# Kernel tuning notes

Hardware: AMD Instinct MI355X
Metric: run time of the kernel (lower is better)

## Reference

```python
import jax, jax.numpy as jnp
from jax import lax
import numpy as np

D_MODEL = 2048
BATCH = 4
SEQ = 4096
DEPTH = 4

GRID_W = 64
CTX_LEN = 256
MLA_HEADS = 8
MLA_Q_LORA = 512
MLA_KV_LORA = 256
MLA_NOPE = 128
MLA_ROPE = 64
MLA_V = 128
NA_HEADS = 16
NA_HEAD_DIM = 64
NA_WIN_ROWS = 8
NA_WIN_COLS = 16
LRU_WIDTH = 1024
LRU_BLOCKS = 16
LRU_BLOCK = LRU_WIDTH // LRU_BLOCKS
LRU_C = 8.0
CONV_WIDTH = 4
N_BRANCH = 3
BRANCH_W = 1024
ROPE_BASE = 10000.0
EPS = 1e-6
Q_BLOCK = 128
N_MIX = MLA_Q_LORA + MLA_KV_LORA + MLA_ROPE + 3 * NA_HEADS * NA_HEAD_DIM + LRU_WIDTH
N_GATE = N_BRANCH * BRANCH_W + N_BRANCH * D_MODEL
N_IN = N_MIX + N_GATE


def rms_norm(x, g):
    x32 = x.astype(jnp.float32)
    y = x32 * lax.rsqrt(jnp.mean(x32 * x32, axis=-1, keepdims=True) + EPS)
    return (y * g.astype(jnp.float32)).astype(x.dtype)


def rope_half(x, ang):
    n = x.shape[-1] // 2
    x1, x2 = x[..., :n], x[..., n:]
    cos = jnp.cos(ang).astype(x.dtype)
    sin = jnp.sin(ang).astype(x.dtype)
    return jnp.concatenate([x1 * cos - x2 * sin, x1 * sin + x2 * cos], axis=-1)


def axial_rope_angles(n_tokens, dim):
    t = jnp.arange(n_tokens)
    row = (t // GRID_W).astype(jnp.float32)
    col = (t % GRID_W).astype(jnp.float32)
    half = dim // 2
    inv = 1.0 / (ROPE_BASE ** (jnp.arange(0, half, 2, dtype=jnp.float32) / half))
    return row[:, None] * inv, col[:, None] * inv


def axial_rope(x, ang_row, ang_col):
    half = x.shape[-1] // 2
    return jnp.concatenate([rope_half(x[..., :half], ang_row), rope_half(x[..., half:], ang_col)], axis=-1)


def mla_branch(p_q, p_kv, p_kr, n_ctx, q_norm_g, kv_norm_g, w_uq, w_ukv, need_ctx):
    B, T, _ = p_q.shape
    S = T - n_ctx
    q = (rms_norm(p_q, q_norm_g) @ w_uq).reshape(B, T, MLA_HEADS, MLA_NOPE + MLA_ROPE)
    kv = (rms_norm(p_kv, kv_norm_g) @ w_ukv).reshape(B, T, MLA_HEADS, MLA_NOPE + MLA_V)
    q_nope, q_rope = q[..., :MLA_NOPE], q[..., MLA_NOPE:]
    k_nope, v = kv[..., :MLA_NOPE], kv[..., MLA_NOPE:]
    ang_r, ang_c = axial_rope_angles(S, MLA_ROPE)
    k_rope = jnp.concatenate([p_kr[:, :n_ctx], axial_rope(p_kr[:, n_ctx:], ang_r, ang_c)], axis=1)
    q_rope_lat = axial_rope(q_rope[:, n_ctx:], ang_r[:, None], ang_c[:, None])
    scale = (MLA_NOPE + MLA_ROPE) ** -0.5

    def attend(qn, qr, kn, kr, vv):
        s = jnp.einsum('bqhd,bkhd->bhqk', qn, kn) + jnp.einsum('bqhr,bkr->bhqk', qr, kr)
        p = jax.nn.softmax(s.astype(jnp.float32) * scale, axis=-1).astype(vv.dtype)
        return jnp.einsum('bhqk,bkhv->bqhv', p, vv)

    n_blk = S // Q_BLOCK
    qn_blk = q_nope[:, n_ctx:].reshape(B, n_blk, Q_BLOCK, MLA_HEADS, MLA_NOPE).transpose(1, 0, 2, 3, 4)
    qr_blk = q_rope_lat.reshape(B, n_blk, Q_BLOCK, MLA_HEADS, MLA_ROPE).transpose(1, 0, 2, 3, 4)
    o = lax.map(lambda qb: attend(qb[0], qb[1], k_nope, k_rope, v), (qn_blk, qr_blk))
    o_lat = o.transpose(1, 0, 2, 3, 4).reshape(B, S, MLA_HEADS * MLA_V)
    o_ctx = None
    if need_ctx:
        o_ctx = attend(q_nope[:, :n_ctx], q_rope[:, :n_ctx], k_nope[:, :n_ctx],
                       k_rope[:, :n_ctx], v[:, :n_ctx]).reshape(B, n_ctx, MLA_HEADS * MLA_V)
    return o_lat, o_ctx


def na_branch(p_q, p_k, p_v, n_ctx, rel_bias, need_ctx):
    B, T, _ = p_q.shape
    S = T - n_ctx
    rows = S // GRID_W
    kr = min(NA_WIN_ROWS, rows)
    kc = NA_WIN_COLS
    H, d = NA_HEADS, NA_HEAD_DIM
    q = p_q.reshape(B, T, H, d)
    k = p_k.reshape(B, T, H, d)
    v = p_v.reshape(B, T, H, d)
    q_ctx, k_ctx, v_ctx = q[:, :n_ctx], k[:, :n_ctx], v[:, :n_ctx]
    q_grid = q[:, n_ctx:].reshape(B, rows, GRID_W, H, d)
    k_grid = k[:, n_ctx:].reshape(B, rows, GRID_W, H, d)
    v_grid = v[:, n_ctx:].reshape(B, rows, GRID_W, H, d)
    cols = np.arange(GRID_W)
    col_start = np.clip(cols - kc // 2, 0, GRID_W - kc)
    col_idx = col_start[:, None] + np.arange(kc)[None, :]
    dc_idx = col_idx - cols[:, None] + (NA_WIN_COLS - 1)
    bias_c = rel_bias[:, :, dc_idx]
    scale = d ** -0.5

    def row_step(i):
        r0 = jnp.clip(i - kr // 2, 0, rows - kr)
        q_row = lax.dynamic_index_in_dim(q_grid, i, axis=1, keepdims=False)
        k_rows = lax.dynamic_slice_in_dim(k_grid, r0, kr, axis=1)
        v_rows = lax.dynamic_slice_in_dim(v_grid, r0, kr, axis=1)
        k_win = k_rows[:, :, col_idx]
        v_win = v_rows[:, :, col_idx]
        dr_idx = r0 + jnp.arange(kr) - i + (NA_WIN_ROWS - 1)
        bias = jnp.take(bias_c, dr_idx, axis=1).transpose(0, 2, 1, 3)
        s_loc = (jnp.einsum('bjhd,brjchd->bhjrc', q_row, k_win).astype(jnp.float32) * scale
                 + bias.astype(jnp.float32)[None])
        s_loc = s_loc.reshape(B, H, GRID_W, kr * kc)
        s_ctx = jnp.einsum('bjhd,bkhd->bhjk', q_row, k_ctx).astype(jnp.float32) * scale
        p = jax.nn.softmax(jnp.concatenate([s_loc, s_ctx], axis=-1), axis=-1).astype(v.dtype)
        p_loc = p[..., :kr * kc].reshape(B, H, GRID_W, kr, kc)
        p_ctx = p[..., kr * kc:]
        return (jnp.einsum('bhjrc,brjchd->bjhd', p_loc, v_win)
                + jnp.einsum('bhjk,bkhd->bjhd', p_ctx, v_ctx))

    o = lax.map(row_step, jnp.arange(rows))
    o_lat = o.transpose(1, 0, 2, 3, 4).reshape(B, S, H * d)
    o_ctx = None
    if need_ctx:
        s = jnp.einsum('bqhd,bkhd->bhqk', q_ctx, k_ctx).astype(jnp.float32) * scale
        p = jax.nn.softmax(s, axis=-1).astype(v.dtype)
        o_ctx = jnp.einsum('bhqk,bkhd->bqhd', p, v_ctx).reshape(B, n_ctx, H * d)
    return o_lat, o_ctx


def depthwise_conv_centred(x, w, b):
    L = x.shape[1]
    left = CONV_WIDTH // 2
    right = CONV_WIDTH - 1 - left
    xp = jnp.pad(x, ((0, 0), (left, right), (0, 0)))
    y = b
    for tap in range(CONV_WIDTH):
        y = y + xp[:, tap:tap + L] * w[tap]
    return y


def linear_combine(e1, e2):
    a1, b1 = e1
    a2, b2 = e2
    return a1 * a2, a2 * b1 + b2


def rglru_scan(x, w_gate, b_gate, lam, h0, reverse):
    B, L, W = x.shape
    x32 = x.astype(jnp.float32)
    xb = x32.reshape(B, L, LRU_BLOCKS, LRU_BLOCK)
    g = (jnp.einsum('blnk,nkj->blnj', xb, w_gate.astype(jnp.float32))
         + b_gate.astype(jnp.float32).reshape(LRU_BLOCKS, 2 * LRU_BLOCK))
    r = jax.nn.sigmoid(g[..., :LRU_BLOCK]).reshape(B, L, W)
    i_g = jax.nn.sigmoid(g[..., LRU_BLOCK:]).reshape(B, L, W)
    log_a = -LRU_C * r * jax.nn.softplus(-lam.astype(jnp.float32))
    a = jnp.exp(log_a)
    u = jnp.sqrt(jnp.maximum(-jnp.expm1(2.0 * log_a), 0.0)) * (i_g * x32)
    edge = -1 if reverse else 0
    u = u.at[:, edge].add(a[:, edge] * h0)
    _, h = lax.associative_scan(linear_combine, (a, u), reverse=reverse, axis=1)
    return h


def rglru_branch(p_x, n_ctx, conv_w, conv_b, w_gate, b_gate, lam, need_ctx):
    B = p_x.shape[0]
    xc = depthwise_conv_centred(p_x[:, :n_ctx], conv_w, conv_b)
    xl = depthwise_conv_centred(p_x[:, n_ctx:], conv_w, conv_b)
    zero = jnp.zeros((B, LRU_WIDTH), jnp.float32)
    hc_f = rglru_scan(xc, w_gate[0], b_gate[0], lam[0], zero, False)
    hc_b = rglru_scan(xc, w_gate[1], b_gate[1], lam[1], zero, True)
    hl_f = rglru_scan(xl, w_gate[0], b_gate[0], lam[0], hc_f[:, -1], False)
    hl_b = rglru_scan(xl, w_gate[1], b_gate[1], lam[1], hc_b[:, 0], True)
    o_lat = (hl_f + hl_b).astype(p_x.dtype)
    o_ctx = (hc_f + hc_b).astype(p_x.dtype) if need_ctx else None
    return o_lat, o_ctx


def merge_branches(o_a, o_b, o_c, pg, w_branch, w_out):
    B, L, _ = o_a.shape
    o = jnp.stack([o_a, o_b, o_c], axis=2)
    gp = pg[..., :N_BRANCH * BRANCH_W].reshape(B, L, N_BRANCH, BRANCH_W)
    mg = pg[..., N_BRANCH * BRANCH_W:].reshape(B, L, N_BRANCH, D_MODEL)
    y = jnp.einsum('blnw,nwd->blnd', o * jax.nn.silu(gp), w_branch)
    return jnp.sum(jax.nn.sigmoid(mg) * y, axis=2) @ w_out


def hybrid_mixer(h_lat, h_ctx, w_in, q_norm_g, kv_norm_g, w_uq, w_ukv, rel_bias,
                 conv_w, conv_b, lru_w_gate, lru_b_gate, lru_lambda, w_branch, w_out, need_ctx):
    n_ctx = h_ctx.shape[1]
    h_all = jnp.concatenate([h_ctx, h_lat], axis=1)
    p = h_all @ w_in[:, :N_MIX]
    na_w = NA_HEADS * NA_HEAD_DIM
    o0 = MLA_Q_LORA
    o1 = o0 + MLA_KV_LORA
    o2 = o1 + MLA_ROPE
    o3 = o2 + na_w
    o4 = o3 + na_w
    o5 = o4 + na_w
    p_q, p_kv, p_kr, na_q, na_k, na_v, p_x = jnp.split(p, [o0, o1, o2, o3, o4, o5], axis=-1)
    a_lat, a_ctx = mla_branch(p_q, p_kv, p_kr, n_ctx, q_norm_g, kv_norm_g, w_uq, w_ukv, need_ctx)
    b_lat, b_ctx = na_branch(na_q, na_k, na_v, n_ctx, rel_bias, need_ctx)
    c_lat, c_ctx = rglru_branch(p_x, n_ctx, conv_w, conv_b, lru_w_gate, lru_b_gate, lru_lambda, need_ctx)
    w_g = w_in[:, N_MIX:]
    y_lat = merge_branches(a_lat, b_lat, c_lat, h_lat @ w_g, w_branch, w_out)
    y_ctx = None
    if need_ctx:
        y_ctx = merge_branches(a_ctx, b_ctx, c_ctx, h_ctx @ w_g, w_branch, w_out)
    return y_lat, y_ctx


def setup_inputs(seed: int = 0) -> dict:
    key = jax.random.key(seed)
    ks = jax.random.split(key, 24)
    f32 = jnp.float32

    def nrm(k, shape, scale):
        return jax.random.normal(k, shape, f32) * scale

    u = jax.random.uniform(ks[15], (DEPTH, 2, LRU_WIDTH), f32, minval=0.9, maxval=0.999)
    a0 = u ** (1.0 / LRU_C)
    lru_lambda = jnp.log(a0) - jnp.log1p(-a0)
    return {
        "x": nrm(ks[0], (BATCH, SEQ, D_MODEL), 1.0),
        "c": nrm(ks[1], (BATCH, D_MODEL), 1.0),
        "ctx": nrm(ks[2], (BATCH, CTX_LEN, D_MODEL), 1.0),
        "c_ctx": nrm(ks[3], (D_MODEL,), 1.0),
        "ada_w": nrm(ks[4], (DEPTH, D_MODEL, 3 * D_MODEL), 0.01),
        "ada_b": nrm(ks[5], (DEPTH, 3 * D_MODEL), 0.02),
        "norm_g": 1.0 + nrm(ks[6], (DEPTH, D_MODEL), 0.02),
# ... rest of the reference not shown
```

## Files before the change

kernel.hip:

```cpp
#include <hip/hip_runtime.h>
#include <hip/hip_cooperative_groups.h>
#include <cstdio>
#include <cstdint>
namespace cg = cooperative_groups;

typedef unsigned short bf16_t;
typedef short bf16x8 __attribute__((ext_vector_type(8)));
typedef float f32x4 __attribute__((ext_vector_type(4)));
typedef float f32x16 __attribute__((ext_vector_type(16)));
typedef unsigned u32x4 __attribute__((ext_vector_type(4)));
typedef unsigned u32x2 __attribute__((ext_vector_type(2)));
#define LAS __attribute__((address_space(3)))

constexpr int DM = 2048, NB = 4, SEQ = 4096, NCTXT = 256, DEPTH = 4;
constexpr int NLAT = NB * SEQ, NCTX = NB * NCTXT, MROWS = NLAT + NCTX;
constexpr int NMIX = 4928, NMIXP = 5120, NGP = 3072, NMG = 6144, NINP = NMIXP + NGP + NMG, NIN = 14144;
constexpr int O_KR = 768, O_NAQ = 832, O_NAK = 1856, O_NAV = 2880, O_PX = 3904;
constexpr float EPS = 1e-6f, LOG2E = 1.4426950408889634f;
constexpr float C_MLA = 0.07216878364870322f * LOG2E;
constexpr float C_NA = 0.125f * LOG2E;
constexpr int NCHUNK = 68;

constexpr size_t al256(size_t x) { return (x + 255) / 256 * 256; }
constexpr size_t WS_WIN = 0;
// ... 199 lines not shown
                        const int col0 = (pn - 32) * 256 + bj * 128 + wc * 32 + 8 * fq;
                        f32x4 v0 = acc[ai][bj][m][0], v1 = acc[ai][bj][m][1]; EPI_FENCE(v0, v1);
#pragma unroll
                        for (int e = 0; e < 4; ++e) { v0[e] = sigmoidf_(v0[e]); v1[e] = sigmoidf_(v1[e]); }
                        *(u32x4*)(mg + (size_t)row * NMG + col0) = pack8(v0, v1);
                    }
                }
        }
    }
};
struct EpiQ {
    bf16_t* q; const float* rsq; const float* cs;
    __device__ __forceinline__ void operator()(const AccT& acc, const pg8::Unit& u, int wr, int wc, int fr, int fq) const {
        const int row0 = u.pm * 256 + wr * 64 + fr, pn = u.pn; const bool lat = u.pm < 64;
#pragma unroll
        for (int ai = 0; ai < 2; ++ai)
#pragma unroll
            for (int m = 0; m < 4; ++m) {
                __builtin_amdgcn_sched_barrier(0); const int row = row0 + ai * 128 + m * 16;
                const f32x4 r0 = *(const f32x4*)(rsq + (size_t)row * 12), r1 = *(const f32x4*)(rsq + (size_t)row * 12 + 4);
                const float ssum = ((r0[0] + r0[1]) + (r0[2] + r0[3])) + ((r1[0] + r1[1]) + (r1[2] + r1[3]));
                const float rinv = rsqrtf(ssum * (1.f / 512.f) + EPS) * C_MLA;
                const int s = row & 4095;
#pragma unroll
                for (int bj = 0; bj < 2; ++bj) {
                    const int g32 = pn * 8 + bj * 4 + wc, t6 = g32 % 6, col0 = g32 * 32 + 8 * fq;
                    f32x4 v0 = acc[ai][bj][m][0], v1 = acc[ai][bj][m][1]; EPI_FENCE(v0, v1); v0 = v0 * rinv; v1 = v1 * rinv;
                    if (t6 >= 4 && lat) {
                        const int pos = (t6 == 4) ? (s >> 6) : (s & 63);
                        const float* cp = cs + (pos * 16 + 8 * (fq & 1)) * 2;
                        const f32x4 c0 = *(const f32x4*)(cp), c1 = *(const f32x4*)(cp + 4), c2 = *(const f32x4*)(cp + 8), c3 = *(const f32x4*)(cp + 12);
                        const float cosv[8] = {c0[0], c0[2], c1[0], c1[2], c2[0], c2[2], c3[0], c3[2]};
                        const float sinv[8] = {c0[1], c0[3], c1[1], c1[3], c2[1], c2[3], c3[1], c3[3]};
                        float x[8] = {v0[0], v0[1], v0[2], v0[3], v1[0], v1[1], v1[2], v1[3]};
#pragma unroll
                        for (int e = 0; e < 8; ++e) { const float p = shx(x[e], fr + 16 * fq, 32); x[e] = (fq < 2) ? (x[e] * cosv[e] - p * sinv[e]) : (p * sinv[e] + x[e] * cosv[e]); }
                        v0 = (f32x4){x[0], x[1], x[2], x[3]}; v1 = (f32x4){x[4], x[5], x[6], x[7]};
                    }
                    *(u32x4*)(q + (size_t)row * 1536 + col0) = pack8(v0, v1);
                }
            }
    }
};
struct EpiKV {
    bf16_t* kv; const float* rsq;
    __device__ __forceinline__ void operator()(const AccT& acc, const pg8::Unit& u, int wr, int wc, int fr, int fq) const {
        const int row0 = u.pm * 256 + wr * 64 + fr, pn = u.pn;
#pragma unroll
        for (int ai = 0; ai < 2; ++ai)
#pragma unroll
            for (int m = 0; m < 4; ++m) {
                __builtin_amdgcn_sched_barrier(0); const int row = row0 + ai * 128 + m * 16;
                const f32x4 r0 = *(const f32x4*)(rsq + (size_t)row * 12 + 8);
                const float rinv = rsqrtf(((r0[0] + r0[1]) + (r0[2] + r0[3])) * (1.f / 256.f) + EPS);
#pragma unroll
                for (int bj = 0; bj < 2; ++bj) {
                    const int col0 = pn * 256 + bj * 128 + wc * 32 + 8 * fq;
                    f32x4 v0 = acc[ai][bj][m][0], v1 = acc[ai][bj][m][1]; EPI_FENCE(v0, v1);
                    *(u32x4*)(kv + (size_t)row * 2048 + col0) = pack8(v0 * rinv, v1 * rinv);
                }
            }
    }
};
struct EpiMerge {
    const bf16_t* mg; float* tmp; bf16_t* merged;
    __device__ __forceinline__ void operator()(const AccT& acc, const pg8::Unit& u, int wr, int wc, int fr, int fq) const {
        const int row0 = u.pm * 256 + wr * 64 + fr, pn = u.pn, z = u.z;
#pragma unroll
        for (int ai = 0; ai < 2; ++ai)
#pragma unroll
            for (int m = 0; m < 4; ++m) {
                __builtin_amdgcn_sched_barrier(0); const int row = row0 + ai * 128 + m * 16;
#pragma unroll
                for (int bj = 0; bj < 2; ++bj) {
                    const int col0 = pn * 256 + bj * 128 + wc * 32 + 8 * fq;
                    const u32x4 gw = *(const u32x4*)(mg + (size_t)row * NMG + z * 2048 + col0);
                    f32x4 v0 = acc[ai][bj][m][0], v1 = acc[ai][bj][m][1]; EPI_FENCE(v0, v1);
                    v0[0] *= bflo(gw.x); v0[1] *= bfhi(gw.x); v0[2] *= bflo(gw.y); v0[3] *= bfhi(gw.y);
                    v1[0] *= bflo(gw.z); v1[1] *= bfhi(gw.z); v1[2] *= bflo(gw.w); v1[3] *= bfhi(gw.w);
                    bf16_t* mp = merged + (size_t)row * 2048 + col0;
                    if (z > 0) { const u32x4 pw = *(const u32x4*)mp;
                        v0[0] += bflo(pw.x); v0[1] += bfhi(pw.x); v0[2] += bflo(pw.y); v0[3] += bfhi(pw.y); v1[0] += bflo(pw.z); v1[1] += bfhi(pw.z); v1[2] += bflo(pw.w); v1[3] += bfhi(pw.w); }
                    *(u32x4*)mp = pack8(v0, v1);
                }
            }
    }
};
struct EpiOut {
    const float* xin; const float* ctxin; float* xcur; const float* mod; int layer;
    __device__ __forceinline__ void operator()(const AccT& acc, const pg8::Unit& u, int wr, int wc, int fr, int fq) const {
        const int row0 = u.pm * 256 + wr * 64 + fr, pn = u.pn; const bool lat = u.pm < 64;
        const float* gt = mod + (size_t)(lat ? (u.pm >> 4) : 4) * 6144 + 4096;
#pragma unroll
        for (int ai = 0; ai < 2; ++ai)
#pragma unroll
            for (int m = 0; m < 4; ++m) {
                __builtin_amdgcn_sched_barrier(0); const int row = row0 + ai * 128 + m * 16;
                const float* xo = (layer == 0) ? (lat ? xin + (size_t)row * 2048 : ctxin + (size_t)(row - NLAT) * 2048) : xcur + (size_t)row * 2048;
#pragma unroll
                for (int bj = 0; bj < 2; ++bj) {
                    const int col0 = pn * 256 + bj * 128 + wc * 32 + 8 * fq;
                    f32x4 v0 = acc[ai][bj][m][0], v1 = acc[ai][bj][m][1]; EPI_FENCE(v0, v1);
                    const f32x4 g0 = *(const f32x4*)(gt + col0), g1 = *(const f32x4*)(gt + col0 + 4);
                    const f32x4 x0 = *(const f32x4*)(xo + col0), x1 = *(const f32x4*)(xo + col0 + 4);
                    *(f32x4*)(xcur + (size_t)row * 2048 + col0) = x0 + g0 * v0;
                    *(f32x4*)(xcur + (size_t)row * 2048 + col0 + 4) = x1 + g1 * v1;
                }
            }
    }
};

namespace mla {
typedef short s16x4 __attribute__((ext_vector_type(4)));
constexpr int SHM_V = 16384, SHM_K = 16384, SHM_KR = 8192;
constexpr int OFF_V = 0, OFF_K = 2 * SHM_V, OFF_KR = OFF_K + 2 * SHM_K, OFF_WS = OFF_KR + 2 * SHM_KR;
constexpr float THR2 = 8.f;
#define KSWZ(row, colB) ((row) * 256 + ((colB) ^ (((row) & 7) << 4)))
#define KRSWZ(row, colB) ((row) * 128 + ((colB) ^ (((row) & 7) << 4)))
#define SBAR() __builtin_amdgcn_sched_barrier(0)
__device__ __forceinline__ void partialSM(f32x16& p0, f32x16& p1, float& m_reg, float& mn, float& alpha) {
    float pmax = p0[0];
#pragma unroll
    for (int r = 1; r < 16; ++r) pmax = fmaxf(pmax, p0[r]);
// ... 130 lines not shown
__device__ __forceinline__ void na_item(const bf16_t* __restrict__ PMIX, const bf16_t* __restrict__ GP, bf16_t* __restrict__ O, const float* __restrict__ bias, int item, int lane, LAS unsigned char* wl) {
    const int q = lane & 31, hi = lane >> 5;
    const bool lat = item < 8192;
    int b, h, gi = 0, jh = 0, qrow;
    if (lat) { b = item >> 11; h = (item >> 7) & 15; gi = (item >> 1) & 63; jh = item & 1; qrow = b * 4096 + gi * 64 + jh * 32 + q; }
    else { const int it = item - 8192; b = it >> 7; h = (it >> 3) & 15; qrow = NLAT + b * 256 + (it & 7) * 32 + q; }
    const int j = jh * 32 + q;
    const int c0 = min(max(j - 8, 0), 48), r0 = min(max(gi - 4, 0), 56);
    const bf16_t* qp = PMIX + (size_t)qrow * NMIXP + O_NAQ + h * 64 + hi * 8;
    bf16x8 qf[4];
#pragma unroll
    for (int ks = 0; ks < 4; ++ks) qf[ks] = *reinterpret_cast<const bf16x8*>(qp + ks * 16);
    f32x16 oT0 = {}, oT1 = {}; float m = -1e30f, l = 0.f;
    const int ntiles = lat ? 24 : 8;
    const float* bh = bias + h * (15 * 31);
#define NA_TROW(t_) ((lat && (t_) < 16) ? (b * 4096 + (r0 + ((t_) >> 1)) * 64 + ((t_) & 1) * 32) : (NLAT + b * 256 + (lat ? (t_) - 16 : (t_)) * 32))
#define NA_LOAD(KF, VV, t_) do { const int kr0_ = NA_TROW(t_); const bf16_t* kp_ = PMIX + (size_t)(kr0_ + q) * NMIXP + O_NAK + h * 64 + hi * 8; \
        _Pragma("unroll") for (int ks = 0; ks < 4; ++ks) KF[ks] = *reinterpret_cast<const bf16x8*>(kp_ + ks * 16); \
        const bf16_t* vp_ = PMIX + (size_t)(kr0_ + (lane >> 1)) * NMIXP + O_NAV + h * 64 + (lane & 1) * 32; \
        _Pragma("unroll") for (int c = 0; c < 4; ++c) VV[c] = *reinterpret_cast<const u32x4*>(vp_ + c * 8); } while (0)
#define NA_TILE(KF, VV, t) do { \
        const bool local = lat && (t) < 16; const int kr = (t) >> 1, kblk = (t) & 1; \
        f32x16 p = {}; \
        _Pragma("unroll") for (int ks = 0; ks < 4; ++ks) p = __builtin_amdgcn_mfma_f32_32x32x16_bf16(KF[ks], qf[ks], p, 0, 0, 0); \
        _Pragma("unroll") for (int c = 0; c < 4; ++c) *(LAS u32x4*)(wl + (lane >> 1) * 144 + (lane & 1) * 64 + c * 16) = VV[c]; \
        if ((t) + 3 < ntiles) NA_LOAD(KF, VV, (t) + 3); \
        if (local) { \
            const float* brow = bh + (r0 + kr - gi + 7) * 31 + 15 - j; \
            _Pragma("unroll") for (int r = 0; r < 16; ++r) { const int kc = kblk * 32 + crow(r, hi); const bool valid = (kc >= c0) && (kc < c0 + 16); \
                const float bv = valid ? brow[kc] : 0.f; p[r] = valid ? fmaf(bv, LOG2E, p[r]) : -INFINITY; } \
        } \
        float tmax = p[0]; \
        _Pragma("unroll") for (int r = 1; r < 16; ++r) tmax = fmaxf(tmax, p[r]); \
        tmax = fmaxf(tmax, shx(tmax, lane, 32)); \
        const float mn = fmaxf(m, tmax), alpha = __builtin_amdgcn_exp2f(m - mn); m = mn; \
        float ps = 0.f; \
        _Pragma("unroll") for (int r = 0; r < 16; ++r) { p[r] = __builtin_amdgcn_exp2f(p[r] - mn); ps += p[r]; } \
        l = l * alpha + ps; \
        _Pragma("unroll") for (int r = 0; r < 16; ++r) { oT0[r] *= alpha; oT1[r] *= alpha; } \
        asm volatile("s_waitcnt lgkmcnt(0)" ::: "memory"); __builtin_amdgcn_wave_barrier(); \
        _Pragma("unroll") for (int ks = 0; ks < 2; ++ks) { \
            u32x4 pw; pw.x = cvt_pk(p[8 * ks + 0], p[8 * ks + 1]); pw.y = cvt_pk(p[8 * ks + 2], p[8 * ks + 3]); pw.z = cvt_pk(p[8 * ks + 4], p[8 * ks + 5]); pw.w = cvt_pk(p[8 * ks + 6], p[8 * ks + 7]); \
            const bf16x8 pf = *reinterpret_cast<bf16x8*>(&pw); \
            _Pragma("unroll") for (int db = 0; db < 2; ++db) { \
                bf16x8 vf; \
                _Pragma("unroll") for (int jj = 0; jj < 8; ++jj) { const int key = 16 * ks + 8 * (jj >> 2) + 4 * hi + (jj & 3); vf[jj] = *(const LAS short*)(wl + key * 144 + (32 * db + q) * 2); } \
                if (db == 0) oT0 = __builtin_amdgcn_mfma_f32_32x32x16_bf16(vf, pf, oT0, 0, 0, 0); \
                else oT1 = __builtin_amdgcn_mfma_f32_32x32x16_bf16(vf, pf, oT1, 0, 0, 0); \
            } \
        } \
        asm volatile("s_waitcnt lgkmcnt(0)" ::: "memory"); __builtin_amdgcn_wave_barrier(); \
    } while (0)
    bf16x8 kfa[4], kfb[4], kfc[4]; u32x4 vva[4], vvb[4], vvc[4];
    NA_LOAD(kfa, vva, 0); NA_LOAD(kfb, vvb, 1); NA_LOAD(kfc, vvc, 2);
    for (int t0 = 0; t0 < ntiles; t0 += 3) {
        NA_TILE(kfa, vva, t0);
        if (t0 + 1 < ntiles) NA_TILE(kfb, vvb, t0 + 1);
        if (t0 + 2 < ntiles) NA_TILE(kfc, vvc, t0 + 2);
    }
#undef NA_TILE
#undef NA_TROW
#undef NA_LOAD
    const float inv = __builtin_amdgcn_rcpf(l + shx(l, lane, 32));
    const size_t ob = (size_t)qrow * 3072 + 1024 + h * 64;
#pragma unroll
    for (int db = 0; db < 2; ++db)
#pragma unroll
        for (int g = 0; g < 4; ++g) {
            const int d = 32 * db + 8 * g + 4 * hi;
            const u32x2 gw = *reinterpret_cast<const u32x2*>(GP + ob + d);
            float v0, v1, v2, v3;
            if (db == 0) { v0 = oT0[4 * g]; v1 = oT0[4 * g + 1]; v2 = oT0[4 * g + 2]; v3 = oT0[4 * g + 3]; } else { v0 = oT1[4 * g]; v1 = oT1[4 * g + 1]; v2 = oT1[4 * g + 2]; v3 = oT1[4 * g + 3]; }
            u32x2 w; w.x = cvt_pk(v0 * inv * bflo(gw.x), v1 * inv * bfhi(gw.x)); w.y = cvt_pk(v2 * inv * bflo(gw.y), v3 * inv * bfhi(gw.y));
// ... 17 lines not shown
            const int chs = blk * 64 + cg8;
            cb0 = *(const f32x4*)(convb + chs); cb1 = *(const f32x4*)(convb + chs + 4);
#pragma unroll
            for (int tap = 0; tap < 4; ++tap) { cw[tap][0] = *(const f32x4*)(convw + tap * 1024 + chs); cw[tap][1] = *(const f32x4*)(convw + tap * 1024 + chs + 4); }
            const bf16_t* wt = WG + (size_t)(dir * 16 + blk) * 128 * 64;
#pragma unroll
            for (int ks = 0; ks < 4; ++ks) { br[ks] = *reinterpret_cast<const bf16x8*>(wt + (size_t)cl * 64 + 16 * ks + 8 * hi); bi[ks] = *reinterpret_cast<const bf16x8*>(wt + (size_t)(64 + cl) * 64 + 16 * ks + 8 * hi); }
            brv = bg[dir * 2048 + blk * 128 + cl]; biv = bg[dir * 2048 + blk * 128 + 64 + cl];
            const float xs = __expf(-lam[dir * 1024 + blk * 64 + cl]);
            sp = xs < 0.05f ? xs * (1.f - xs * (0.5f - xs * ((1.f / 3.f) - xs * (0.25f - xs * 0.2f)))) : __logf(1.f + xs);
        }
        const int seg0 = row0 < NLAT ? (row0 & ~4095) : (NLAT + ((row0 - NLAT) & ~255)), seg1 = seg0 + (row0 < NLAT ? 4096 : 256);
        {
            const int row = row0 + tl_s, chs = blk * 64 + cg8;
            f32x4 x0 = cb0, x1 = cb1;
#pragma unroll
            for (int tap = 0; tap < 4; ++tap) {
                const int rr = row + tap - 2;
                if (rr >= seg0 && rr < seg1) {
                    const u32x4 pv = *(const u32x4*)(PMIX + (size_t)rr * NMIXP + O_PX + chs);
                    x0 += cw[tap][0] * (f32x4){bflo(pv.x), bfhi(pv.x), bflo(pv.y), bfhi(pv.y)};
                    x1 += cw[tap][1] * (f32x4){bflo(pv.z), bfhi(pv.z), bflo(pv.w), bfhi(pv.w)};
                }
            }
            *(LAS f32x4*)(xcf + tl_s * 68 + cg8) = x0; *(LAS f32x4*)(xcf + tl_s * 68 + cg8 + 4) = x1;
            *(LAS u32x4*)(xcb + tl_s * 144 + cg8 * 2) = pack8(x0, x1);
        }
        __syncthreads();
        {
            const int ch = blk * 64 + cl;
            f32x16 accR = {}, accI = {};
#pragma unroll
            for (int ks = 0; ks < 4; ++ks) {
                const bf16x8 af = *(const LAS bf16x8*)(xcb + (32 * th + q) * 144 + (16 * ks + 8 * hi) * 2);
                accR = __builtin_amdgcn_mfma_f32_32x32x16_bf16(af, br[ks], accR, 0, 0, 0);
                accI = __builtin_amdgcn_mfma_f32_32x32x16_bf16(af, bi[ks], accI, 0, 0, 0);
            }
#pragma unroll
            for (int r = 0; r < 16; ++r) {
                const int tl = 32 * th + crow(r, hi);
                const float rg = sigmoidf_(accR[r] + brv), ig = sigmoidf_(accI[r] + biv);
                const float log_a = -8.f * rg * sp, av = __expf(log_a), ym = -2.f * log_a;
                const float om = ym < 0.1f ? ym * (1.f - ym * (0.5f - ym * ((1.f / 6.f) - ym * ((1.f / 24.f) - ym * (1.f / 120.f))))) : 1.f - __expf(-ym);
                const float u = __builtin_sqrtf(fmaxf(om, 0.f)) * (ig * xcf[tl * 68 + cl]);
                const size_t idx = ((size_t)dir * MROWS + row0 + tl) * 1024 + ch;
                LA[idx] = av; LU[idx] = u;
            }
        }
        __syncthreads();
    }
}
__device__ __forceinline__ int chunk_row0(int b, int c) { return c < 4 ? NLAT + b * 256 + c * 64 : b * 4096 + (c - 4) * 64; }
__device__ __forceinline__ void lru_pass1_item(const float* __restrict__ LA, const float* __restrict__ LU, float* __restrict__ AGG, int item) {
    const int g = item * 512 + opaque_v(threadIdx.x), ch = (g & 255) * 4, dir = (g >> 8) & 1, bc = g >> 9, c = bc % NCHUNK, b = bc / NCHUNK;
    const int row0 = chunk_row0(b, c);
    const float* ap = LA + ((size_t)dir * MROWS + row0) * 1024 + ch; const float* up = LU + ((size_t)dir * MROWS + row0) * 1024 + ch;
    f32x4 A = {1.f, 1.f, 1.f, 1.f}, H = {0.f, 0.f, 0.f, 0.f};
#pragma unroll 8
    for (int t = 0; t < 64; ++t) { const int tt = dir ? 63 - t : t; const f32x4 a = *(const f32x4*)(ap + (size_t)tt * 1024), u = *(const f32x4*)(up + (size_t)tt * 1024); A *= a; H = a * H + u; }
    float* o = AGG + (((size_t)(dir * NB + b) * NCHUNK + c) * 1024 + ch) * 2;
    *(f32x4*)o = (f32x4){A[0], H[0], A[1], H[1]}; *(f32x4*)(o + 4) = (f32x4){A[2], H[2], A[3], H[3]};
}
__device__ __forceinline__ void lru_pass3_item(const float* __restrict__ LA, const float* __restrict__ LU, const float* __restrict__ AGG, const bf16_t* __restrict__ GP, bf16_t* __restrict__ O, int item, LAS unsigned char* lds) {
    const int tid = opaque_v(threadIdx.x);
    const int cg = item & 7, bc = item >> 3, c = bc % NCHUNK, b = bc / NCHUNK, row0 = chunk_row0(b, c), ch0 = cg * 128;
    LAS float* S = (LAS float*)lds;
    LAS float* CX = (LAS float*)(lds + 131072);
    {
        f32x4 tv[16];
#pragma unroll
        for (int p = 0; p < 16; ++p) { const int e = p * 512 + tid, arr = e >> 11, rem = e & 2047, tok = rem >> 5, c4 = rem & 31;
            tv[p] = *(const f32x4*)(((arr & 1) ? LU : LA) + ((size_t)(arr >> 1) * MROWS + row0 + tok) * 1024 + ch0 + c4 * 4); }
#pragma unroll
        for (int p = 0; p < 16; ++p) { const int e = p * 512 + tid, arr = e >> 11, rem = e & 2047, tok = rem >> 5, c4 = rem & 31;
            *(LAS f32x4*)(S + (arr * 64 + tok) * 128 + c4 * 4) = tv[p]; }
    }
    const int dir = (tid >> 7) & 1, ch = tid & 127, half = tid >> 8;
    float cA = 1.f, cH = 0.f;
    {
        const float* ag = AGG + ((size_t)(dir * NB + b) * NCHUNK * 1024 + ch0 + ch) * 2;
        const int n = dir == 0 ? c : (c < 4 ? 3 - c : 4 + (NCHUNK - 1 - c));
        const int k0 = half ? (n >> 1) : 0, k1 = half ? n : (n >> 1);
#pragma unroll 8
        for (int k = k0; k < k1; ++k) { const int cc = dir == 0 ? k : ((c < 4 || k < 4) ? 3 - k : NCHUNK - 1 - (k - 4));
            const f32x2_t q_ = *(const f32x2_t*)(ag + (size_t)cc * 2048); cA *= q_[0]; cH = q_[0] * cH + q_[1]; }
    }
    if (half) { CX[(tid - 256) * 2] = cA; CX[(tid - 256) * 2 + 1] = cH; }
    __syncthreads();
    if (tid < 256) {
        float h = CX[tid * 2] * cH + CX[tid * 2 + 1];
        LAS float* sa = S + (dir * 2) * 64 * 128 + ch; LAS float* su = sa + 64 * 128;
#pragma unroll 8
        for (int t = 0; t < 64; ++t) { const int tt = dir ? 63 - t : t; h = sa[tt * 128] * h + su[tt * 128]; su[tt * 128] = h; }
    }
    __syncthreads();
#pragma unroll
    for (int p = 0; p < 4; ++p) { const int e = p * 512 + tid, tok = e >> 5, c4 = e & 31;
        const f32x4 hf = *(const LAS f32x4*)(S + (1 * 64 + tok) * 128 + c4 * 4), hb = *(const LAS f32x4*)(S + (3 * 64 + tok) * 128 + c4 * 4);
        const size_t oi = (size_t)(row0 + tok) * 3072 + 2048 + ch0 + c4 * 4; const u32x2 gw = *(const u32x2*)(GP + oi);
        u32x2 w; w.x = cvt_pk((hf[0] + hb[0]) * bflo(gw.x), (hf[1] + hb[1]) * bfhi(gw.x)); w.y = cvt_pk((hf[2] + hb[2]) * bflo(gw.y), (hf[3] + hb[3]) * bfhi(gw.y));
        *(u32x2*)(O + oi) = w; }
    __syncthreads();
}

__device__ __forceinline__ void transpose_item(const float* __restrict__ W, int ld_src, int k0, int n0src, const float* __restrict__ kscale, bf16_t* __restrict__ WT, int ldt, int n0dst, LAS float* scr, int lane) {
#pragma unroll 8
    for (int i = 0; i < 32; ++i) { const int kk = 2 * i + (lane >> 5); float v = W[(size_t)(k0 + kk) * ld_src + n0src + (lane & 31)]; if (kscale) v *= kscale[k0 + kk]; scr[kk * 33 + (lane & 31)] = v; }
    asm volatile("s_waitcnt lgkmcnt(0)" ::: "memory"); __builtin_amdgcn_wave_barrier();
    const int c = lane & 7;
#pragma unroll
    for (int jn = 0; jn < 4; ++jn) { const int n = (lane >> 3) + 8 * jn; const LAS float* s = scr + (8 * c) * 33 + n;
        u32x4 o; o.x = cvt_pk(s[0 * 33], s[1 * 33]); o.y = cvt_pk(s[2 * 33], s[3 * 33]); o.z = cvt_pk(s[4 * 33], s[5 * 33]); o.w = cvt_pk(s[6 * 33], s[7 * 33]);
        *(u32x4*)(WT + (size_t)(n0dst + n) * ldt + k0 + 8 * c) = o; }
// ... 182 lines not shown
#pragma unroll
            for (int jv = 0; jv < 8; ++jv) { const int col = 4 * (lane + 64 * jv);
                const f32x4 gg = *(const f32x4*)(norm_g + layer * DM + col), sh = *(const f32x4*)(mr + col), sc = *(const f32x4*)(mr + 2048 + col);
                const f32x4 hh = (v[jv] * rinv * gg) * (sc + 1.f) + sh;
                u32x2 w; w.x = cvt_pk(hh[0], hh[1]); w.y = cvt_pk(hh[2], hh[3]); *(u32x2*)(HB + (size_t)row * DM + col) = w; }
        } }
        XSYNC();
        {
            PHASE_IDS
            pg8::Gemm g{HB, WIN + (size_t)layer * NINP * DM, DM, DM, DM, 0, 0}; pg8::Sched S; S.init(MROWS, NINP, G, bid, 1);
            EpiIn E{PMIX, GP, MG, RSQ};
            pg8::gemm_phase<EpiIn>(lds, g, S, E);
        }
        XSYNC();
        {
            PHASE_IDS
            { pg8::Gemm g{PMIX, WUQ + (size_t)layer * 1536 * 512, NMIXP, 512, 512, 0, 0}; pg8::Sched S; S.init(MROWS, 1536, G, bid, 1);
              EpiQ E{QB, RSQ, ROPE}; pg8::gemm_phase<EpiQ>(lds, g, S, E); }
            { pg8::Gemm g{PMIX + 512, WUKV + (size_t)layer * 2048 * 256, NMIXP, 256, 256, 0, 0}; pg8::Sched S; S.init(MROWS, 2048, G, bid, 1);
              EpiKV E{KVB, RSQ}; pg8::gemm_phase<EpiKV>(lds, g, S, E); }
            for (int i = bid * 512 + tid; i < MROWS * 4; i += G * 512) {
                const int row = i >> 2, hf = (i >> 1) & 1, sub = i & 1;
                const bf16_t* src = PMIX + (size_t)row * NMIXP + O_KR + 32 * hf + 8 * sub;
                u32x4 a = *(const u32x4*)src, b2 = *(const u32x4*)(src + 16);
                if (row < NLAT) {
                    const int s = row & 4095, pos = hf ? (s & 63) : (s >> 6);
                    const float* cp = ROPE + (pos * 16 + 8 * sub) * 2;
                    float x1[8] = {bflo(a.x), bfhi(a.x), bflo(a.y), bfhi(a.y), bflo(a.z), bfhi(a.z), bflo(a.w), bfhi(a.w)};
                    float x2[8] = {bflo(b2.x), bfhi(b2.x), bflo(b2.y), bfhi(b2.y), bflo(b2.z), bfhi(b2.z), bflo(b2.w), bfhi(b2.w)};
                    float o1[8], o2[8];
#pragma unroll
                    for (int e = 0; e < 8; ++e) { const float cv = cp[2 * e], sv = cp[2 * e + 1]; o1[e] = x1[e] * cv - x2[e] * sv; o2[e] = x1[e] * sv + x2[e] * cv; }
                    a.x = cvt_pk(o1[0], o1[1]); a.y = cvt_pk(o1[2], o1[3]); a.z = cvt_pk(o1[4], o1[5]); a.w = cvt_pk(o1[6], o1[7]);
                    b2.x = cvt_pk(o2[0], o2[1]); b2.y = cvt_pk(o2[2], o2[3]); b2.z = cvt_pk(o2[4], o2[5]); b2.w = cvt_pk(o2[6], o2[7]);
                }
                bf16_t* dst = KRB + (size_t)row * 64 + 32 * hf + 8 * sub;
                *(u32x4*)dst = a; *(u32x4*)(dst + 16) = b2;
            }
            __syncthreads();
            lru_gate_phase(PMIX, WG + (size_t)layer * 32 * 128 * 64, conv_w + (size_t)layer * 4 * 1024, conv_b + (size_t)layer * 1024, b_gate + (size_t)layer * 2 * 2048, lam_in + (size_t)layer * 2 * 1024, LA, LU, bid, G, lds);
        }
        XSYNC();
        {
            PHASE_IDS
            const int nmla = 512 + (need_ctx ? 32 : 0);
            for (int u = bid; u < nmla; u += G) {
                if (u < 512) { const int b = u >> 7, h = (u >> 4) & 7, qb = u & 15;
                    mla::attn_unit(QB, KVB, KRB, GP, OB, b * 4096 + qb * 256, h, b * 4096, NLAT + b * 256, 64, 68, (char*)lds_raw); }
                else { const int b = (u - 512) >> 3, h = (u - 512) & 7;
                    mla::attn_unit(QB, KVB, KRB, GP, OB, NLAT + b * 256, h, 0, NLAT + b * 256, 0, 4, (char*)lds_raw); }
            }
            __syncthreads();
            const int nna = 8192 + (need_ctx ? 512 : 0);
            for (int it = gw; it < nna; it += NGW) na_item(PMIX, GP, OB, rel_bias + (size_t)layer * 16 * 15 * 31, it, lane, lds + wid * 4608);
            for (int it = bid; it < (NB * NCHUNK * 2 * 256) / 512; it += G) lru_pass1_item(LA, LU, AGG, it);
        }
        XSYNC();
        { PHASE_IDS
        for (int it = bid; it < NB * NCHUNK * 8; it += G) lru_pass3_item(LA, LU, AGG, GP, OB, it, lds); }
        XSYNC();
        {
            PHASE_IDS
            const int Mrows = need_ctx ? MROWS : NLAT;
            pg8::Gemm g{OB, WBR + (size_t)layer * 3 * 2048 * 1024, 3072, 1024, 1024, 1024, (size_t)2048 * 1024}; pg8::Sched S; S.init(Mrows, DM, G, bid, 3);
            EpiMerge E{MG, MTMP, HB}; pg8::gemm_phase<EpiMerge>(lds, g, S, E);
        }
        XSYNC();
        {
            PHASE_IDS
// ... 39 lines not shown
```

Measured before the change: 10.51 ms.

## Batch epilogue loads, stage NA bias in LDS, pack LRU state as bf16 pairs

Several unrelated edits land together. The GEMM epilogues (Q, KV, merge, out) now issue their global loads (rsq, gate, previous merged, residual) in batches ahead of the compute so more loads are in flight. Neighbourhood attention preloads its relative-position bias into LDS, cuts K/V prefetch depth from 3 to 2 tiles, and gets a larger per-wave LDS slice. The LRU gate phase stores 1-a and u packed as bf16 pairs in one 32-bit word instead of two fp32 arrays, which halves scan memory traffic but lowers the precision of the recurrence coefficients, and the conv taps use clamped unconditional loads.

Result: faster. 9.939 ms (-5.4%).

```diff
diff --git a/kernel.hip b/kernel.hip
--- a/kernel.hip
+++ b/kernel.hip
@@ -237,13 +237,17 @@
     __device__ __forceinline__ void operator()(const AccT& acc, const pg8::Unit& u, int wr, int wc, int fr, int fq) const {
         const int row0 = u.pm * 256 + wr * 64 + fr, pn = u.pn; const bool lat = u.pm < 64;
 #pragma unroll
-        for (int ai = 0; ai < 2; ++ai)
+        for (int ai = 0; ai < 2; ++ai) {
+          float rinv4[4];
+          { f32x4 ra[4], rb[4];
+#pragma unroll
+            for (int i = 0; i < 4; ++i) { const int row = row0 + ai * 128 + i * 16; ra[i] = *(const f32x4*)(rsq + (size_t)row * 12); rb[i] = *(const f32x4*)(rsq + (size_t)row * 12 + 4); }
+#pragma unroll
+            for (int i = 0; i < 4; ++i) rinv4[i] = rsqrtf((((ra[i][0] + ra[i][1]) + (ra[i][2] + ra[i][3])) + ((rb[i][0] + rb[i][1]) + (rb[i][2] + rb[i][3]))) * (1.f / 512.f) + EPS) * C_MLA; }
 #pragma unroll
             for (int m = 0; m < 4; ++m) {
                 __builtin_amdgcn_sched_barrier(0); const int row = row0 + ai * 128 + m * 16;
-                const f32x4 r0 = *(const f32x4*)(rsq + (size_t)row * 12), r1 = *(const f32x4*)(rsq + (size_t)row * 12 + 4);
-                const float ssum = ((r0[0] + r0[1]) + (r0[2] + r0[3])) + ((r1[0] + r1[1]) + (r1[2] + r1[3]));
-                const float rinv = rsqrtf(ssum * (1.f / 512.f) + EPS) * C_MLA;
+                const float rinv = rinv4[m];
                 const int s = row & 4095;
 #pragma unroll
                 for (int bj = 0; bj < 2; ++bj) {
@@ -263,6 +267,7 @@
                     *(u32x4*)(q + (size_t)row * 1536 + col0) = pack8(v0, v1);
                 }
             }
+        }
     }
 };
 struct EpiKV {
@@ -270,12 +275,17 @@
     __device__ __forceinline__ void operator()(const AccT& acc, const pg8::Unit& u, int wr, int wc, int fr, int fq) const {
         const int row0 = u.pm * 256 + wr * 64 + fr, pn = u.pn;
 #pragma unroll
-        for (int ai = 0; ai < 2; ++ai)
+        for (int ai = 0; ai < 2; ++ai) {
+          float rinv4[4];
+          { f32x4 ra[4];
+#pragma unroll
+            for (int i = 0; i < 4; ++i) { const int row = row0 + ai * 128 + i * 16; ra[i] = *(const f32x4*)(rsq + (size_t)row * 12 + 8); }
+#pragma unroll
+            for (int i = 0; i < 4; ++i) rinv4[i] = rsqrtf(((ra[i][0] + ra[i][1]) + (ra[i][2] + ra[i][3])) * (1.f / 256.f) + EPS); }
 #pragma unroll
             for (int m = 0; m < 4; ++m) {
                 __builtin_amdgcn_sched_barrier(0); const int row = row0 + ai * 128 + m * 16;
-                const f32x4 r0 = *(const f32x4*)(rsq + (size_t)row * 12 + 8);
-                const float rinv = rsqrtf(((r0[0] + r0[1]) + (r0[2] + r0[3])) * (1.f / 256.f) + EPS);
+                const float rinv = rinv4[m];
 #pragma unroll
                 for (int bj = 0; bj < 2; ++bj) {
                     const int col0 = pn * 256 + bj * 128 + wc * 32 + 8 * fq;
@@ -283,6 +293,7 @@
                     *(u32x4*)(kv + (size_t)row * 2048 + col0) = pack8(v0 * rinv, v1 * rinv);
                 }
             }
+        }
     }
 };
 struct EpiMerge {
@@ -290,23 +301,20 @@
     __device__ __forceinline__ void operator()(const AccT& acc, const pg8::Unit& u, int wr, int wc, int fr, int fq) const {
         const int row0 = u.pm * 256 + wr * 64 + fr, pn = u.pn, z = u.z;
 #pragma unroll
-        for (int ai = 0; ai < 2; ++ai)
-#pragma unroll
-            for (int m = 0; m < 4; ++m) {
-                __builtin_amdgcn_sched_barrier(0); const int row = row0 + ai * 128 + m * 16;
-#pragma unroll
-                for (int bj = 0; bj < 2; ++bj) {
-                    const int col0 = pn * 256 + bj * 128 + wc * 32 + 8 * fq;
-                    const u32x4 gw = *(const u32x4*)(mg + (size_t)row * NMG + z * 2048 + col0);
-                    f32x4 v0 = acc[ai][bj][m][0], v1 = acc[ai][bj][m][1]; EPI_FENCE(v0, v1);
-                    v0[0] *= bflo(gw.x); v0[1] *= bfhi(gw.x); v0[2] *= bflo(gw.y); v0[3] *= bfhi(gw.y);
-                    v1[0] *= bflo(gw.z); v1[1] *= bfhi(gw.z); v1[2] *= bflo(gw.w); v1[3] *= bfhi(gw.w);
-                    bf16_t* mp = merged + (size_t)row * 2048 + col0;
-                    if (z > 0) { const u32x4 pw = *(const u32x4*)mp;
-                        v0[0] += bflo(pw.x); v0[1] += bfhi(pw.x); v0[2] += bflo(pw.y); v0[3] += bfhi(pw.y); v1[0] += bflo(pw.z); v1[1] += bfhi(pw.z); v1[2] += bflo(pw.w); v1[3] += bfhi(pw.w); }
-                    *(u32x4*)mp = pack8(v0, v1);
-                }
-            }
+        for (int ai = 0; ai < 2; ++ai) {
+            u32x4 gw8[8], pw8[8];
+#pragma unroll
+            for (int i = 0; i < 8; ++i) { const int row = row0 + ai * 128 + (i >> 1) * 16, col0 = pn * 256 + (i & 1) * 128 + wc * 32 + 8 * fq;
+                gw8[i] = *(const u32x4*)(mg + (size_t)row * NMG + z * 2048 + col0);
+                pw8[i] = (z > 0) ? *(const u32x4*)(merged + (size_t)row * 2048 + col0) : (u32x4){0u, 0u, 0u, 0u}; }
+#pragma unroll
+            for (int i = 0; i < 8; ++i) { const int m = i >> 1, bj = i & 1; const int row = row0 + ai * 128 + m * 16, col0 = pn * 256 + bj * 128 + wc * 32 + 8 * fq;
+                f32x4 v0 = acc[ai][bj][m][0], v1 = acc[ai][bj][m][1]; EPI_FENCE(v0, v1);
+                const u32x4 gw = gw8[i], pw = pw8[i];
+                v0[0] = v0[0] * bflo(gw.x) + bflo(pw.x); v0[1] = v0[1] * bfhi(gw.x) + bfhi(pw.x); v0[2] = v0[2] * bflo(gw.y) + bflo(pw.y); v0[3] = v0[3] * bfhi(gw.y) + bfhi(pw.y);
+                v1[0] = v1[0] * bflo(gw.z) + bflo(pw.z); v1[1] = v1[1] * bfhi(gw.z) + bfhi(pw.z); v1[2] = v1[2] * bflo(gw.w) + bflo(pw.w); v1[3] = v1[3] * bfhi(gw.w) + bfhi(pw.w);
+                *(u32x4*)(merged + (size_t)row * 2048 + col0) = pack8(v0, v1); }
+        }
     }
 };
 struct EpiOut {
@@ -315,21 +323,20 @@
         const int row0 = u.pm * 256 + wr * 64 + fr, pn = u.pn; const bool lat = u.pm < 64;
         const float* gt = mod + (size_t)(lat ? (u.pm >> 4) : 4) * 6144 + 4096;
 #pragma unroll
-        for (int ai = 0; ai < 2; ++ai)
-#pragma unroll
-            for (int m = 0; m < 4; ++m) {
-                __builtin_amdgcn_sched_barrier(0); const int row = row0 + ai * 128 + m * 16;
+        for (int hq = 0; hq < 4; ++hq) {
+            const int ai = hq >> 1, m0 = (hq & 1) * 2;
+            f32x4 xa[4], xb[4];
+#pragma unroll
+            for (int i = 0; i < 4; ++i) { const int row = row0 + ai * 128 + (m0 + (i >> 1)) * 16, col0 = pn * 256 + (i & 1) * 128 + wc * 32 + 8 * fq;
                 const float* xo = (layer == 0) ? (lat ? xin + (size_t)row * 2048 : ctxin + (size_t)(row - NLAT) * 2048) : xcur + (size_t)row * 2048;
-#pragma unroll
-                for (int bj = 0; bj < 2; ++bj) {
-                    const int col0 = pn * 256 + bj * 128 + wc * 32 + 8 * fq;
-                    f32x4 v0 = acc[ai][bj][m][0], v1 = acc[ai][bj][m][1]; EPI_FENCE(v0, v1);
-                    const f32x4 g0 = *(const f32x4*)(gt + col0), g1 = *(const f32x4*)(gt + col0 + 4);
-                    const f32x4 x0 = *(const f32x4*)(xo + col0), x1 = *(const f32x4*)(xo + col0 + 4);
-                    *(f32x4*)(xcur + (size_t)row * 2048 + col0) = x0 + g0 * v0;
-                    *(f32x4*)(xcur + (size_t)row * 2048 + col0 + 4) = x1 + g1 * v1;
-                }
-            }
+                xa[i] = *(const f32x4*)(xo + col0); xb[i] = *(const f32x4*)(xo + col0 + 4); }
+#pragma unroll
+            for (int i = 0; i < 4; ++i) { const int m = m0 + (i >> 1), bj = i & 1; const int row = row0 + ai * 128 + m * 16, col0 = pn * 256 + bj * 128 + wc * 32 + 8 * fq;
+                f32x4 v0 = acc[ai][bj][m][0], v1 = acc[ai][bj][m][1]; EPI_FENCE(v0, v1);
+                const f32x4 g0 = *(const f32x4*)(gt + col0), g1 = *(const f32x4*)(gt + col0 + 4);
+                *(f32x4*)(xcur + (size_t)row * 2048 + col0) = xa[i] + g0 * v0;
+                *(f32x4*)(xcur + (size_t)row * 2048 + col0 + 4) = xb[i] + g1 * v1; }
+        }
     }
 };
 
@@ -490,6 +497,12 @@
     f32x16 oT0 = {}, oT1 = {}; float m = -1e30f, l = 0.f;
     const int ntiles = lat ? 24 : 8;
     const float* bh = bias + h * (15 * 31);
+    LAS float* lbias = (LAS float*)(wl + 4608);
+    if (lat) {
+#pragma unroll
+        for (int i = 0; i < 4; ++i) { const int e = lane * 4 + i, krr = e >> 5, dc = e & 31; lbias[e] = bh[(r0 + krr - gi + 7) * 31 + min(dc, 30)] * LOG2E; }
+        asm volatile("s_waitcnt vmcnt(0) lgkmcnt(0)" ::: "memory"); __builtin_amdgcn_wave_barrier();
+    }
 #define NA_TROW(t_) ((lat && (t_) < 16) ? (b * 4096 + (r0 + ((t_) >> 1)) * 64 + ((t_) & 1) * 32) : (NLAT + b * 256 + (lat ? (t_) - 16 : (t_)) * 32))
 #define NA_LOAD(KF, VV, t_) do { const int kr0_ = NA_TROW(t_); const bf16_t* kp_ = PMIX + (size_t)(kr0_ + q) * NMIXP + O_NAK + h * 64 + hi * 8; \
         _Pragma("unroll") for (int ks = 0; ks < 4; ++ks) KF[ks] = *reinterpret_cast<const bf16x8*>(kp_ + ks * 16); \
@@ -500,11 +513,13 @@
         f32x16 p = {}; \
         _Pragma("unroll") for (int ks = 0; ks < 4; ++ks) p = __builtin_amdgcn_mfma_f32_32x32x16_bf16(KF[ks], qf[ks], p, 0, 0, 0); \
         _Pragma("unroll") for (int c = 0; c < 4; ++c) *(LAS u32x4*)(wl + (lane >> 1) * 144 + (lane & 1) * 64 + c * 16) = VV[c]; \
-        if ((t) + 3 < ntiles) NA_LOAD(KF, VV, (t) + 3); \
+        if ((t) + 2 < ntiles) NA_LOAD(KF, VV, (t) + 2); \
         if (local) { \
-            const float* brow = bh + (r0 + kr - gi + 7) * 31 + 15 - j; \
-            _Pragma("unroll") for (int r = 0; r < 16; ++r) { const int kc = kblk * 32 + crow(r, hi); const bool valid = (kc >= c0) && (kc < c0 + 16); \
-                const float bv = valid ? brow[kc] : 0.f; p[r] = valid ? fmaf(bv, LOG2E, p[r]) : -INFINITY; } \
+            const LAS float* brow = lbias + kr * 32; \
+            _Pragma("unroll") for (int r8 = 0; r8 < 16; r8 += 4) { float bv8[4]; \
+                _Pragma("unroll") for (int r = 0; r < 4; ++r) { const int kc = kblk * 32 + crow(r8 + r, hi); bv8[r] = brow[min(max(kc - j + 15, 0), 30)]; } \
+                _Pragma("unroll") for (int r = 0; r < 4; ++r) asm volatile("" : "+v"(bv8[r]));     \
+                _Pragma("unroll") for (int r = 0; r < 4; ++r) { const int kc = kblk * 32 + crow(r8 + r, hi); const bool valid = (kc >= c0) && (kc < c0 + 16); p[r8 + r] = valid ? p[r8 + r] + bv8[r] : -INFINITY; } } \
         } \
         float tmax = p[0]; \
         _Pragma("unroll") for (int r = 1; r < 16; ++r) tmax = fmaxf(tmax, p[r]); \
@@ -527,12 +542,11 @@
         } \
         asm volatile("s_waitcnt lgkmcnt(0)" ::: "memory"); __builtin_amdgcn_wave_barrier(); \
     } while (0)
-    bf16x8 kfa[4], kfb[4], kfc[4]; u32x4 vva[4], vvb[4], vvc[4];
-    NA_LOAD(kfa, vva, 0); NA_LOAD(kfb, vvb, 1); NA_LOAD(kfc, vvc, 2);
-    for (int t0 = 0; t0 < ntiles; t0 += 3) {
+    bf16x8 kfa[4], kfb[4]; u32x4 vva[4], vvb[4];
+    NA_LOAD(kfa, vva, 0); NA_LOAD(kfb, vvb, 1);
+    for (int t0 = 0; t0 < ntiles; t0 += 2) {
         NA_TILE(kfa, vva, t0);
-        if (t0 + 1 < ntiles) NA_TILE(kfb, vvb, t0 + 1);
-        if (t0 + 2 < ntiles) NA_TILE(kfc, vvc, t0 + 2);
+        NA_TILE(kfb, vvb, t0 + 1);
     }
 #undef NA_TILE
 #undef NA_TROW
@@ -580,14 +594,14 @@
         {
             const int row = row0 + tl_s, chs = blk * 64 + cg8;
             f32x4 x0 = cb0, x1 = cb1;
+            u32x4 pv4[4];
+#pragma unroll
+            for (int tap = 0; tap < 4; ++tap) { const int rr = min(max(row + tap - 2, seg0), seg1 - 1); pv4[tap] = *(const u32x4*)(PMIX + (size_t)rr * NMIXP + O_PX + chs); }
 #pragma unroll
             for (int tap = 0; tap < 4; ++tap) {
-                const int rr = row + tap - 2;
-                if (rr >= seg0 && rr < seg1) {
-                    const u32x4 pv = *(const u32x4*)(PMIX + (size_t)rr * NMIXP + O_PX + chs);
-                    x0 += cw[tap][0] * (f32x4){bflo(pv.x), bfhi(pv.x), bflo(pv.y), bfhi(pv.y)};
-                    x1 += cw[tap][1] * (f32x4){bflo(pv.z), bfhi(pv.z), bflo(pv.w), bfhi(pv.w)};
-                }
+                const int rr = row + tap - 2; const float ok = (rr >= seg0 && rr < seg1) ? 1.f : 0.f; const u32x4 pv = pv4[tap];
+                x0 += (cw[tap][0] * ok) * (f32x4){bflo(pv.x), bfhi(pv.x), bflo(pv.y), bfhi(pv.y)};
+                x1 += (cw[tap][1] * ok) * (f32x4){bflo(pv.z), bfhi(pv.z), bflo(pv.w), bfhi(pv.w)};
             }
             *(LAS f32x4*)(xcf + tl_s * 68 + cg8) = x0; *(LAS f32x4*)(xcf + tl_s * 68 + cg8 + 4) = x1;
             *(LAS u32x4*)(xcb + tl_s * 144 + cg8 * 2) = pack8(x0, x1);
@@ -606,11 +620,12 @@
             for (int r = 0; r < 16; ++r) {
                 const int tl = 32 * th + crow(r, hi);
                 const float rg = sigmoidf_(accR[r] + brv), ig = sigmoidf_(accI[r] + biv);
-                const float log_a = -8.f * rg * sp, av = __expf(log_a), ym = -2.f * log_a;
+                const float log_a = -8.f * rg * sp, ym = -2.f * log_a, y1 = -log_a;
                 const float om = ym < 0.1f ? ym * (1.f - ym * (0.5f - ym * ((1.f / 6.f) - ym * ((1.f / 24.f) - ym * (1.f / 120.f))))) : 1.f - __expf(-ym);
+                const float oma = y1 < 0.1f ? y1 * (1.f - y1 * (0.5f - y1 * ((1.f / 6.f) - y1 * ((1.f / 24.f) - y1 * (1.f / 120.f))))) : 1.f - __expf(-y1);
                 const float u = __builtin_sqrtf(fmaxf(om, 0.f)) * (ig * xcf[tl * 68 + cl]);
                 const size_t idx = ((size_t)dir * MROWS + row0 + tl) * 1024 + ch;
-                LA[idx] = av; LU[idx] = u;
+                ((unsigned*)LA)[idx] = cvt_pk(oma, u);
             }
         }
         __syncthreads();
@@ -620,26 +635,27 @@
 __device__ __forceinline__ void lru_pass1_item(const float* __restrict__ LA, const float* __restrict__ LU, float* __restrict__ AGG, int item) {
     const int g = item * 512 + opaque_v(threadIdx.x), ch = (g & 255) * 4, dir = (g >> 8) & 1, bc = g >> 9, c = bc % NCHUNK, b = bc / NCHUNK;
     const int row0 = chunk_row0(b, c);
-    const float* ap = LA + ((size_t)dir * MROWS + row0) * 1024 + ch; const float* up = LU + ((size_t)dir * MROWS + row0) * 1024 + ch;
+    const unsigned* ap = (const unsigned*)LA + ((size_t)dir * MROWS + row0) * 1024 + ch; (void)LU;
     f32x4 A = {1.f, 1.f, 1.f, 1.f}, H = {0.f, 0.f, 0.f, 0.f};
 #pragma unroll 8
-    for (int t = 0; t < 64; ++t) { const int tt = dir ? 63 - t : t; const f32x4 a = *(const f32x4*)(ap + (size_t)tt * 1024), u = *(const f32x4*)(up + (size_t)tt * 1024); A *= a; H = a * H + u; }
+    for (int t = 0; t < 64; ++t) { const int tt = dir ? 63 - t : t; const u32x4 w = *(const u32x4*)(ap + (size_t)tt * 1024);
+        const f32x4 a = {1.f - bflo(w.x), 1.f - bflo(w.y), 1.f - bflo(w.z), 1.f - bflo(w.w)}, u = {bfhi(w.x), bfhi(w.y), bfhi(w.z), bfhi(w.w)}; A *= a; H = a * H + u; }
     float* o = AGG + (((size_t)(dir * NB + b) * NCHUNK + c) * 1024 + ch) * 2;
     *(f32x4*)o = (f32x4){A[0], H[0], A[1], H[1]}; *(f32x4*)(o + 4) = (f32x4){A[2], H[2], A[3], H[3]};
 }
 __device__ __forceinline__ void lru_pass3_item(const float* __restrict__ LA, const float* __restrict__ LU, const float* __restrict__ AGG, const bf16_t* __restrict__ GP, bf16_t* __restrict__ O, int item, LAS unsigned char* lds) {
     const int tid = opaque_v(threadIdx.x);
     const int cg = item & 7, bc = item >> 3, c = bc % NCHUNK, b = bc / NCHUNK, row0 = chunk_row0(b, c), ch0 = cg * 128;
-    LAS float* S = (LAS float*)lds;
-    LAS float* CX = (LAS float*)(lds + 131072);
+    LAS unsigned* S = (LAS unsigned*)lds;
+    LAS float* CX = (LAS float*)(lds + 65536);
     {
-        f32x4 tv[16];
-#pragma unroll
-        for (int p = 0; p < 16; ++p) { const int e = p * 512 + tid, arr = e >> 11, rem = e & 2047, tok = rem >> 5, c4 = rem & 31;
-            tv[p] = *(const f32x4*)(((arr & 1) ? LU : LA) + ((size_t)(arr >> 1) * MROWS + row0 + tok) * 1024 + ch0 + c4 * 4); }
-#pragma unroll
-        for (int p = 0; p < 16; ++p) { const int e = p * 512 + tid, arr = e >> 11, rem = e & 2047, tok = rem >> 5, c4 = rem & 31;
-            *(LAS f32x4*)(S + (arr * 64 + tok) * 128 + c4 * 4) = tv[p]; }
+        u32x4 tv[8];
+#pragma unroll
+        for (int p = 0; p < 8; ++p) { const int e = p * 512 + tid, arr = e >> 11, rem = e & 2047, tok = rem >> 5, c4 = rem & 31;
+            tv[p] = *(const u32x4*)((const unsigned*)LA + ((size_t)arr * MROWS + row0 + tok) * 1024 + ch0 + c4 * 4); }
+#pragma unroll
+        for (int p = 0; p < 8; ++p) { const int e = p * 512 + tid, arr = e >> 11, rem = e & 2047, tok = rem >> 5, c4 = rem & 31;
+            *(LAS u32x4*)(S + (arr * 64 + tok) * 128 + c4 * 4) = tv[p]; }
     }
     const int dir = (tid >> 7) & 1, ch = tid & 127, half = tid >> 8;
     float cA = 1.f, cH = 0.f;
@@ -655,14 +671,14 @@
     __syncthreads();
     if (tid < 256) {
         float h = CX[tid * 2] * cH + CX[tid * 2 + 1];
-        LAS float* sa = S + (dir * 2) * 64 * 128 + ch; LAS float* su = sa + 64 * 128;
+        LAS unsigned* su = S + dir * 64 * 128 + ch;
 #pragma unroll 8
-        for (int t = 0; t < 64; ++t) { const int tt = dir ? 63 - t : t; h = sa[tt * 128] * h + su[tt * 128]; su[tt * 128] = h; }
+        for (int t = 0; t < 64; ++t) { const int tt = dir ? 63 - t : t; const unsigned w = su[tt * 128]; h = (1.f - bflo(w)) * h + bfhi(w); su[tt * 128] = __float_as_uint(h); }
     }
     __syncthreads();
 #pragma unroll
     for (int p = 0; p < 4; ++p) { const int e = p * 512 + tid, tok = e >> 5, c4 = e & 31;
-        const f32x4 hf = *(const LAS f32x4*)(S + (1 * 64 + tok) * 128 + c4 * 4), hb = *(const LAS f32x4*)(S + (3 * 64 + tok) * 128 + c4 * 4);
+        const f32x4 hf = *(const LAS f32x4*)(S + (0 * 64 + tok) * 128 + c4 * 4), hb = *(const LAS f32x4*)(S + (1 * 64 + tok) * 128 + c4 * 4);
         const size_t oi = (size_t)(row0 + tok) * 3072 + 2048 + ch0 + c4 * 4; const u32x2 gw = *(const u32x2*)(GP + oi);
         u32x2 w; w.x = cvt_pk((hf[0] + hb[0]) * bflo(gw.x), (hf[1] + hb[1]) * bfhi(gw.x)); w.y = cvt_pk((hf[2] + hb[2]) * bflo(gw.y), (hf[3] + hb[3]) * bfhi(gw.y));
         *(u32x2*)(O + oi) = w; }
@@ -875,11 +891,15 @@
         }
         XSYNC();
         {
+            {
             PHASE_IDS
             { pg8::Gemm g{PMIX, WUQ + (size_t)layer * 1536 * 512, NMIXP, 512, 512, 0, 0}; pg8::Sched S; S.init(MROWS, 1536, G, bid, 1);
               EpiQ E{QB, RSQ, ROPE}; pg8::gemm_phase<EpiQ>(lds, g, S, E); }
             { pg8::Gemm g{PMIX + 512, WUKV + (size_t)layer * 2048 * 256, NMIXP, 256, 256, 0, 0}; pg8::Sched S; S.init(MROWS, 2048, G, bid, 1);
               EpiKV E{KVB, RSQ}; pg8::gemm_phase<EpiKV>(lds, g, S, E); }
+            }
+            {
+            PHASE_IDS
             for (int i = bid * 512 + tid; i < MROWS * 4; i += G * 512) {
                 const int row = i >> 2, hf = (i >> 1) & 1, sub = i & 1;
                 const bf16_t* src = PMIX + (size_t)row * NMIXP + O_KR + 32 * hf + 8 * sub;
@@ -900,6 +920,7 @@
             }
             __syncthreads();
             lru_gate_phase(PMIX, WG + (size_t)layer * 32 * 128 * 64, conv_w + (size_t)layer * 4 * 1024, conv_b + (size_t)layer * 1024, b_gate + (size_t)layer * 2 * 2048, lam_in + (size_t)layer * 2 * 1024, LA, LU, bid, G, lds);
+            }
         }
         XSYNC();
         {
@@ -913,7 +934,7 @@
             }
             __syncthreads();
             const int nna = 8192 + (need_ctx ? 512 : 0);
-            for (int it = gw; it < nna; it += NGW) na_item(PMIX, GP, OB, rel_bias + (size_t)layer * 16 * 15 * 31, it, lane, lds + wid * 4608);
+            for (int it = gw; it < nna; it += NGW) na_item(PMIX, GP, OB, rel_bias + (size_t)layer * 16 * 15 * 31, it, lane, lds + wid * 5632);
             for (int it = bid; it < (NB * NCHUNK * 2 * 256) / 512; it += G) lru_pass1_item(LA, LU, AGG, it);
         }
         XSYNC();
```
